# Performance work log

Measured on AMD Instinct MI355X. Metric: run time of the kernel, lower is better.

Reference implementation:

```python
import jax, jax.numpy as jnp
from jax import lax
import numpy as np

D_MODEL = 2048
BATCH = 4
SEQ = 8192
DEPTH = 1

MIX_WIDTH = D_MODEL
NSA_HEAD_DIM = 64
NSA_HEADS = (MIX_WIDTH // 2) // NSA_HEAD_DIM
NSA_KV_HEADS = max(1, NSA_HEADS // 4)
NSA_GROUP = NSA_HEADS // NSA_KV_HEADS
NSA_WIDTH = NSA_HEADS * NSA_HEAD_DIM
NSA_KV_WIDTH = NSA_KV_HEADS * NSA_HEAD_DIM
CMP_LEN = 32
CMP_STRIDE = 16
CMP_HIDDEN = 128
SLC_BLOCK = 64
SLC_TOPK = 16
SLC_LOCAL = 2
WINDOW = 512
NSA_QBLOCK = 64
SLC_FORCE_SCORE = 1e4
NEG_INF = -1e30
RET_HEADS = 8
RET_WIDTH = MIX_WIDTH - NSA_WIDTH
RET_V_DIM = RET_WIDTH // RET_HEADS
RET_QK_DIM = RET_V_DIM
RET_CHUNK = 128
IN_SIZES = (NSA_WIDTH,) + (NSA_KV_WIDTH,) * 6 + (3 * NSA_HEADS, RET_HEADS * RET_QK_DIM, RET_HEADS * RET_QK_DIM, RET_WIDTH, RET_WIDTH)
IN_WIDTH = NSA_WIDTH + 6 * NSA_KV_WIDTH + 3 * NSA_HEADS + 2 * RET_HEADS * RET_QK_DIM + 2 * RET_WIDTH
PEER_HEADS = 8
PEER_N_KEYS = 128
PEER_EXPERTS = PEER_N_KEYS * PEER_N_KEYS
PEER_TOPK = 16
PEER_QUERY_DIM = 256
PEER_CHUNK = 128
EPS = 1e-6


F32 = jnp.float32


def rmsnorm(x, g):
    xf = x.astype(F32)
    y = xf * lax.rsqrt(jnp.mean(xf * xf, axis=-1, keepdims=True) + EPS)
    return (y * g.astype(F32)).astype(x.dtype)


def alibi_slopes(n):
    return jnp.exp2(-8.0 * (jnp.arange(n, dtype=F32) + 1.0) / n)


def split_cols(a, sizes):
    idx = []
    acc = 0
    for s in sizes[:-1]:
        acc += s
        idx.append(acc)
    return jnp.split(a, idx, axis=-1)


def nsa_compress(k, pe, w1, w2, idx):
    B, n_cmp, L = k.shape[0], idx.shape[0], idx.shape[1]
    blk = k[:, idx] + pe[:, None, :]
    blk = jnp.swapaxes(blk, 2, 3).reshape(B, n_cmp, NSA_KV_HEADS, L * NSA_HEAD_DIM)
    out = jax.nn.gelu(blk @ w1) @ w2
    return jnp.swapaxes(out, 1, 2)


def nsa_attention(q, kc, vc, ks, vs, kw, vw, gates, pe_k, pe_v, ck_w1, ck_w2, cv_w1, cv_w2):
    B, S = q.shape[0], q.shape[1]
    G, R, dk, QB = NSA_KV_HEADS, NSA_GROUP, NSA_HEAD_DIM, NSA_QBLOCK
    scale = dk ** -0.5
    dt = q.dtype
    n_cmp = (S - CMP_LEN) // CMP_STRIDE + 1
    cmp_idx = np.arange(n_cmp)[:, None] * CMP_STRIDE + np.arange(CMP_LEN)[None, :]
    cmp_end = jnp.asarray(cmp_idx[:, -1], jnp.int32)
    Kc = nsa_compress(kc, pe_k, ck_w1, ck_w2, cmp_idx)
    Vc = nsa_compress(vc, pe_v, cv_w1, cv_w2, cmp_idx)
    n_slc = S // SLC_BLOCK
    top_n = min(SLC_TOPK, n_slc)
    slc_start = np.arange(n_slc) * SLC_BLOCK
    overlap = jnp.asarray(((cmp_idx[:, :1] < slc_start[None, :] + SLC_BLOCK)
                           & (cmp_idx[:, -1:] >= slc_start[None, :])).astype(np.float32))
    Ks = ks.reshape(B, n_slc, SLC_BLOCK, G, dk).transpose(0, 3, 1, 2, 4)
    Vs = vs.reshape(B, n_slc, SLC_BLOCK, G, dk).transpose(0, 3, 1, 2, 4)
    Kw = jnp.pad(kw, ((0, 0), (WINDOW, 0), (0, 0), (0, 0)))
    Vw = jnp.pad(vw, ((0, 0), (WINDOW, 0), (0, 0), (0, 0)))
    slopes = alibi_slopes(NSA_HEADS).reshape(G, R)[:, :, None, None]
    nqb = S // QB
    qb = q.reshape(B, nqb, QB, G, R, dk).transpose(1, 0, 3, 4, 2, 5)
    gb = gates.reshape(B, nqb, QB, G, R, 3).transpose(1, 0, 3, 4, 2, 5)
    b_ix = jnp.arange(B)[:, None, None, None]
    g_ix = jnp.arange(G)[None, :, None, None]
    blk_ids = jnp.arange(n_slc)
    in_blk = jnp.arange(SLC_BLOCK)
    win_off = jnp.arange(WINDOW + QB)

    def query_block(args):
        i, qi, gi = args
        t = i * QB + jnp.arange(QB)
        d_c = t[:, None] - cmp_end[None, :]
        valid_c = d_c >= 0
        s_c = jnp.einsum('bgrqd,bgnd->bgrqn', qi, Kc).astype(F32) * scale - slopes * d_c.astype(F32)
        p_c = jnp.where(valid_c, jax.nn.softmax(jnp.where(valid_c, s_c, NEG_INF), axis=-1), 0.0)
        o_c = jnp.einsum('bgrqn,bgnd->bgrqd', p_c.astype(dt), Vc)
        imp = jnp.einsum('bgrqn,nm->bgqm', p_c, overlap)
        back = (t // SLC_BLOCK)[:, None] - blk_ids[None, :]
        valid_s = back >= 0
        forced = valid_s & ((blk_ids[None, :] == 0) | (back < SLC_LOCAL))
        imp = jnp.where(forced, SLC_FORCE_SCORE, jnp.where(valid_s, imp, -1.0))
        _, sel = lax.top_k(imp, top_n)
        K_sel = Ks[b_ix, g_ix, sel].reshape(B, G, QB, top_n * SLC_BLOCK, dk)
        V_sel = Vs[b_ix, g_ix, sel].reshape(B, G, QB, top_n * SLC_BLOCK, dk)
        pos_s = (sel[..., None] * SLC_BLOCK + in_blk).reshape(B, G, QB, top_n * SLC_BLOCK)
        d_s = (t[None, None, :, None] - pos_s)[:, :, None]
        s_s = jnp.einsum('bgrqd,bgqkd->bgrqk', qi, K_sel).astype(F32) * scale - slopes * d_s.astype(F32)
        p_s = jax.nn.softmax(jnp.where(d_s >= 0, s_s, NEG_INF), axis=-1)
        o_s = jnp.einsum('bgrqk,bgqkd->bgrqd', p_s.astype(dt), V_sel)
        K_w = lax.dynamic_slice_in_dim(Kw, i * QB, WINDOW + QB, axis=1)
        V_w = lax.dynamic_slice_in_dim(Vw, i * QB, WINDOW + QB, axis=1)
        pos_w = i * QB - WINDOW + win_off
        d_w = t[:, None] - pos_w[None, :]
        valid_w = (d_w >= 0) & (d_w < WINDOW) & (pos_w[None, :] >= 0)
        s_w = jnp.einsum('bgrqd,bkgd->bgrqk', qi, K_w).astype(F32) * scale - slopes * d_w.astype(F32)
        p_w = jax.nn.softmax(jnp.where(valid_w, s_w, NEG_INF), axis=-1)
        o_w = jnp.einsum('bgrqk,bkgd->bgrqd', p_w.astype(dt), V_w)
        gw = jax.nn.sigmoid(gi.astype(F32))
        o = gw[..., 0:1] * o_c + gw[..., 1:2] * o_s + gw[..., 2:3] * o_w
        return o.astype(dt)

    out = lax.map(query_block, (jnp.arange(nqb), qb, gb))
    return out.transpose(1, 0, 4, 2, 3, 5).reshape(B, S, NSA_HEADS, dk)


def retention(q, k, v, gate, g_out):
    B, S = q.shape[0], q.shape[1]
    H, dk, dv, C = RET_HEADS, RET_QK_DIM, RET_V_DIM, RET_CHUNK
    nC = S // C
    dt = q.dtype
    lg = jnp.log1p(-jnp.exp2(-5.0 - jnp.arange(H, dtype=F32)))
    pos = jnp.arange(C, dtype=F32)
    diff = pos[:, None] - pos[None, :]
    intra_decay = jnp.where(diff >= 0, jnp.exp(lg[:, None, None] * jnp.maximum(diff, 0.0)), 0.0)
    k_decay = jnp.exp(lg[:, None] * (C - 1.0 - pos))
    q_decay = jnp.exp(lg[:, None] * (pos + 1.0))
    chunk_decay = jnp.exp(lg * C)

    def to_chunks(a):
        return a.reshape(B, nC, C, H, a.shape[-1]).transpose(0, 3, 1, 2, 4).astype(F32)

    qc = to_chunks(q)
    kc = to_chunks(k) * (dk ** -0.5)
    vc = to_chunks(v)
    att = jnp.einsum('bhncd,bhnsd->bhncs', qc, kc) * intra_decay[:, None]
    o_intra = jnp.einsum('bhncs,bhnse->bhnce', att, vc)
    kv = jnp.einsum('bhncd,bhnce->nbhde', kc * k_decay[:, None, :, None], vc)

    def step(state, kv_n):
        return state * chunk_decay[None, :, None, None] + kv_n, state

    _, r_prev = lax.scan(step, jnp.zeros((B, H, dk, dv), F32), kv)
    o_cross = jnp.einsum('bhncd,nbhde->bhnce', qc * q_decay[:, None, :, None], r_prev)
    o = (o_intra + o_cross).transpose(0, 2, 3, 1, 4).reshape(B, S, H, dv)
    mu = jnp.mean(o, axis=-1, keepdims=True)
    var = jnp.mean(jnp.square(o - mu), axis=-1, keepdims=True)
    y = (o - mu) * lax.rsqrt(var + EPS) * g_out.astype(F32)
    return (jax.nn.silu(gate.astype(F32)) * y.reshape(B, S, H * dv)).astype(dt)


def peer_ffn(h, w_q, sub_keys, w_u, w_v):
    B, S, D = h.shape
    T = B * S
    K = PEER_TOPK
    dt = h.dtype
    hf = h.reshape(T, D)
    q = (hf @ w_q).reshape(T, PEER_HEADS, 2, PEER_QUERY_DIM // 2)
    s_half = jnp.einsum('thpd,hpkd->thpk', q, sub_keys).astype(F32)
    v_half, i_half = lax.top_k(s_half, K)
    cand_s = (v_half[:, :, 0, :, None] + v_half[:, :, 1, None, :]).reshape(T, PEER_HEADS, K * K)
    cand_i = (i_half[:, :, 0, :, None] * PEER_N_KEYS + i_half[:, :, 1, None, :]).reshape(T, PEER_HEADS, K * K)
    top_s, pick = lax.top_k(cand_s, K)
    experts = jnp.take_along_axis(cand_i, pick, axis=-1)
    gates = jax.nn.softmax(top_s, axis=-1)
    n_chunks = T // PEER_CHUNK
    E = PEER_HEADS * K

    def chunk(args):
        hc, ec, gc = args
        a = jnp.einsum('cd,ced->ce', hc, w_u[ec]).astype(F32)
        coef = (gc * jax.nn.gelu(a)).astype(dt)
        return jnp.einsum('ce,ced->cd', coef, w_v[ec])

    out = lax.map(chunk, (hf.reshape(n_chunks, PEER_CHUNK, D),
                          experts.reshape(n_chunks, PEER_CHUNK, E),
                          gates.reshape(n_chunks, PEER_CHUNK, E)))
    return out.reshape(B, S, D).astype(dt)


def setup_inputs(seed: int = 0) -> dict:
    key = jax.random.key(seed)
    ks = jax.random.split(key, 24)
    L = DEPTH

    def nrm(k, shape, s):
        return jax.random.normal(k, shape, F32) * s

    return {
        "x": nrm(ks[0], (BATCH, SEQ, D_MODEL), 1.0),
        "c": nrm(ks[1], (BATCH, D_MODEL), 1.0),
        "w_ada": nrm(ks[2], (L, D_MODEL, 6 * D_MODEL), 0.5 * D_MODEL ** -0.5),
        "b_ada": nrm(ks[3], (L, 6 * D_MODEL), 0.01),
        "g_norm_mix": 1.0 + nrm(ks[4], (L, D_MODEL), 0.02),
        "g_norm_ffn": 1.0 + nrm(ks[5], (L, D_MODEL), 0.02),
        "g_norm_final": 1.0 + nrm(ks[6], (D_MODEL,), 0.02),
        "w_in": nrm(ks[7], (L, D_MODEL, IN_WIDTH), D_MODEL ** -0.5),
        "cmp_pe_k": nrm(ks[8], (L, CMP_LEN, NSA_HEAD_DIM), 0.1),
        "cmp_pe_v": nrm(ks[9], (L, CMP_LEN, NSA_HEAD_DIM), 0.1),
        "cmp_k_w1": nrm(ks[10], (L, CMP_LEN * NSA_HEAD_DIM, CMP_HIDDEN), (CMP_LEN * NSA_HEAD_DIM) ** -0.5),
        "cmp_k_w2": nrm(ks[11], (L, CMP_HIDDEN, NSA_HEAD_DIM), CMP_HIDDEN ** -0.5),
        "cmp_v_w1": nrm(ks[12], (L, CMP_LEN * NSA_HEAD_DIM, CMP_HIDDEN), (CMP_LEN * NSA_HEAD_DIM) ** -0.5),
# ... rest of the reference not shown
```

## Files before the change

### kernel.hip

```cpp
#include <hip/hip_runtime.h>
#include <hip/hip_cooperative_groups.h>
#include <stdint.h>
#include <cstdio>
#include <cstring>
namespace cg = cooperative_groups;

#define DEV __device__ __forceinline__
typedef unsigned short bf16_t;
typedef short bf16x8 __attribute__((ext_vector_type(8)));
typedef float f32x4 __attribute__((ext_vector_type(4)));
typedef unsigned u32x4 __attribute__((ext_vector_type(4)));
typedef unsigned u32x2 __attribute__((ext_vector_type(2)));

constexpr int D = 2048, NB = 4, S = 8192, T = NB * S;
constexpr int LDY = 6784;
constexpr int LDT = T + 192;
constexpr int C_QA = 0, C_KC = 1024, C_VC = 1280, C_KS = 1536, C_VS = 1792, C_KW = 2048, C_VW = 2304,
              C_QR = 2560, C_KR = 3584, C_VR = 4608, C_GR = 5632, C_GA = 6656;
constexpr int R_VS = 0, R_VW = 256, R_KR = 512, R_VR = 1536, NYT = 2560;
constexpr int LDS_BYTES = 73728;
constexpr float LOG2E = 1.4426950408889634f;

struct Params {
  const float *x, *c, *w_ada, *b_ada, *g_mix, *g_ffn, *g_final, *w_in, *pe_k, *pe_v, *ck_w1, *ck_w2, *cv_w1, *cv_w2,
// ... 43 lines not shown
  if (mode == 1) {
    if (n < 2560) sc = n;
    else if (n < 6656) sc = n + 48;
    else if (n < 6704) sc = n - 6656 + 2560;
    else { sc = 0; ok = false; }
  }
#pragma unroll
  for (int i = 0; i < 16; ++i) {
    const int kk = ty + 4 * i;
    tile[kk * 65 + tx] = ok ? src[(size_t)(k0 + kk) * ld_src + sc] : 0.f;
  }
  __syncthreads();
  const int nn = tid >> 2, kc = (tid & 3) * 16;
  unsigned w[8];
#pragma unroll
  for (int j = 0; j < 8; ++j) w[j] = pk_bf16(tile[(kc + 2 * j) * 65 + nn], tile[(kc + 2 * j + 1) * 65 + nn]);
  u32x4* d = (u32x4*)(dst + (size_t)(n0 + nn) * Kdim + k0 + kc);
  d[0] = (u32x4){w[0], w[1], w[2], w[3]};
  d[1] = (u32x4){w[4], w[5], w[6], w[7]};
  __syncthreads();
}

DEV void convert_unit(const float* __restrict__ src, bf16_t* __restrict__ dst, int unit) {
  const int tid = threadIdx.x;
#pragma unroll
  for (int i = 0; i < 4; ++i) {
    const size_t e = (size_t)unit * 8192 + i * 2048 + tid * 8;
    const f32x4 a = *(const f32x4*)(src + e), b = *(const f32x4*)(src + e + 4);
    *(u32x4*)(dst + e) = (u32x4){pk_bf16(a[0], a[1]), pk_bf16(a[2], a[3]), pk_bf16(b[0], b[1]), pk_bf16(b[2], b[3])};
  }
}

typedef float f32x2v __attribute__((ext_vector_type(2)));
DEV unsigned pk4_fp8(float a, float b, float c, float d) {
  int w = __builtin_amdgcn_cvt_pk_fp8_f32(a, b, 0, false);
  w = __builtin_amdgcn_cvt_pk_fp8_f32(c, d, w, true);
  return (unsigned)w;
}
DEV void convert_unit_fp8(const float* __restrict__ src, unsigned char* __restrict__ dst, int unit, float scale) {
  const int tid = threadIdx.x;
#pragma unroll
  for (int i = 0; i < 2; ++i) {
    const size_t e = (size_t)unit * 8192 + i * 4096 + tid * 16;
    f32x4 a[4];
#pragma unroll
    for (int j = 0; j < 4; ++j) a[j] = *(const f32x4*)(src + e + 4 * j) * scale;
    *(u32x4*)(dst + e) = (u32x4){pk4_fp8(a[0][0], a[0][1], a[0][2], a[0][3]), pk4_fp8(a[1][0], a[1][1], a[1][2], a[1][3]),
                                 pk4_fp8(a[2][0], a[2][1], a[2][2], a[2][3]), pk4_fp8(a[3][0], a[3][1], a[3][2], a[3][3])};
  }
}
constexpr float U8_SCALE = 64.0f, V8_SCALE = 4.0f;

DEV void phase0(const Params& p, char* lds) {
  float* fl = (float*)lds;
  const int tid = threadIdx.x;
  constexpr int U_MOD = 768, U_WIN = 106 * 32, U_W1 = 128, U_W2 = 4, U_CB = 32;
  constexpr int TOT = U_MOD + U_WIN + U_W1 + U_W2 + U_CB;
  for (int u0 = blockIdx.x; u0 < TOT; u0 += gridDim.x) {
    int u = u0;
    if (u < U_MOD) {
      const int colblk = u % 48, ks = u / 48;
      for (int i = tid; i < 512; i += 256) {
        const int b = i >> 7, k = i & 127;
        const float cv = p.c[b * D + ks * 128 + k];
        fl[i] = cv * sigmoidf_(cv);
      }
      __syncthreads();
      const int col = colblk * 256 + tid;
      float a0 = 0, a1 = 0, a2 = 0, a3 = 0;
      const float* wp = p.w_ada + (size_t)(ks * 128) * 12288 + col;
#pragma unroll 8
      for (int k = 0; k < 128; ++k) {
        const float w = wp[(size_t)k * 12288];
        a0 += fl[k] * w; a1 += fl[128 + k] * w; a2 += fl[256 + k] * w; a3 += fl[384 + k] * w;
      }
      float* mp = p.mod_part + (size_t)ks * 4 * 12288 + col;
      mp[0] = a0; mp[12288] = a1; mp[2 * 12288] = a2; mp[3 * 12288] = a3;
      __syncthreads();
      continue;
    }
    u -= U_MOD;
    if (u < U_WIN) { transpose_tile(p.w_in, 6704, 1, p.WinT, 2048, (u >> 5) * 64, (u & 31) * 64, fl); continue; }
    u -= U_WIN;
    if (u < U_W1) {
      const int kv = u >> 6, r = u & 63;
      transpose_tile(kv ? p.cv_w1 : p.ck_w1, 128, 0, p.w1T + (size_t)kv * 128 * 2048, 2048, (r >> 5) * 64, (r & 31) * 64, fl);
      continue;
    }
    u -= U_W1;
    if (u < U_W2) {
      const int kv = u >> 1, r = u & 1;
      transpose_tile(kv ? p.cv_w2 : p.ck_w2, 64, 0, p.w2T + (size_t)kv * 64 * 128, 128, 0, r * 64, fl);
      continue;
    }
    u -= U_W2;
    if (u < U_CB) {
      const int kv = u >> 4, ks = u & 15, j = tid & 127, half = tid >> 7;
      const float* pe = kv ? p.pe_v : p.pe_k;
      const float* w1 = kv ? p.cv_w1 : p.ck_w1;
      const int i0 = ks * 128 + half * 64;
      float a = 0.f;
#pragma unroll 8
      for (int i = 0; i < 64; ++i) a += pe[i0 + i] * w1[(size_t)(i0 + i) * 128 + j];
      p.cbias[(kv * 32 + ks * 2 + half) * 128 + j] = a;
      continue;
    }
  }
}

DEV void phase1(const Params& p) {
  const int tid = threadIdx.x;
  for (int u = blockIdx.x; u < 192; u += gridDim.x) {
    const int idx = u * 256 + tid;
    const int col = idx % 12288;
    float a = p.b_ada[col];
#pragma unroll
    for (int ks = 0; ks < 16; ++ks) a += p.mod_part[(size_t)ks * 4 * 12288 + idx];
    p.mod[idx] = a;
  }
}

DEV void rms_mod_phase(const float* __restrict__ xin, const float* __restrict__ g, const float* __restrict__ mod, int shift_idx,
                       int scale_idx, bf16_t* __restrict__ dst) {
  const int lane = threadIdx.x & 63, wid = threadIdx.x >> 6;
  for (int u = blockIdx.x; u < T / 4; u += gridDim.x) {
    const int tok = u * 4 + wid, b = tok / S;
    const float* xr = xin + (size_t)tok * D;
    f32x4 v[8];
    float ss = 0.f;
#pragma unroll
    for (int i = 0; i < 8; ++i) {
      v[i] = *(const f32x4*)(xr + i * 256 + lane * 4);
      ss += v[i][0] * v[i][0] + v[i][1] * v[i][1] + v[i][2] * v[i][2] + v[i][3] * v[i][3];
    }
    ss = wave_sum(ss);
    const float rstd = rsqrtf(ss * (1.0f / D) + 1e-6f);
    const float* sh = mod + (size_t)b * 12288 + shift_idx * D;
    const float* sc = mod + (size_t)b * 12288 + scale_idx * D;
#pragma unroll
    for (int i = 0; i < 8; ++i) {
      const int col = i * 256 + lane * 4;
      const f32x4 gg = *(const f32x4*)(g + col), s1 = *(const f32x4*)(sc + col), s0 = *(const f32x4*)(sh + col);
      float y[4];
#pragma unroll
      for (int j = 0; j < 4; ++j) y[j] = v[i][j] * rstd * gg[j] * (1.0f + s1[j]) + s0[j];
      *(u32x2*)(dst + (size_t)tok * D + col) = (u32x2){pk_bf16(y[0], y[1]), pk_bf16(y[2], y[3])};
    }
  }
}

constexpr int GL = 72;
template <class Epi>
DEV void gemm_phase(const bf16_t* __restrict__ A, const bf16_t* __restrict__ Bt, int M, int N, int K, char* lds, const Epi& epi,
                    int panel_blocks = 0, unsigned* panel_cnt = nullptr) {
  bf16_t* sbuf = (bf16_t*)lds;
  const int ntn = N / 128, ntm = M / 128, nk = K / 64;
  const int xcd = blockIdx.x & 7, jb = blockIdx.x >> 3, bpx = (gridDim.x + 7 - xcd) >> 3;
  const int nsgn = (ntn + 7) >> 3, nsuper = (ntm >> 3) * nsgn;
  const int niter = panel_blocks > 0 ? ((int)blockIdx.x < panel_blocks ? (ntm * ntn - (int)blockIdx.x + panel_blocks - 1) / panel_blocks : 0)
                                     : ((nsuper - xcd + 7) >> 3) * (jb < 64 ? (64 - jb + bpx - 1) / bpx : 0);
  const int npb = jb < 64 ? (64 - jb + bpx - 1) / bpx : 0;
  for (int it = 0; it < niter; ++it) {
    int tm, tn;
    if (panel_blocks > 0) { const int i = (int)blockIdx.x + it * panel_blocks; tm = i / ntn; tn = i - tm * ntn; }
    else {
      const int sidx = xcd + 8 * (it / npb), jj = jb + bpx * (it % npb);
      tm = (sidx / nsgn) * 8 + (jj >> 3); tn = (sidx % nsgn) * 8 + (jj & 7);
      if (tn >= ntn) continue;
    }
    const int tid = opaque_tid(), lane = tid & 63, wid = tid >> 6, wm = wid >> 1, wn = wid & 1, lr = lane & 15, quad = lane >> 4;
    const int srow = tid >> 3, skc = (tid & 7) * 8;
    const bf16_t* Ag = A + (size_t)(tm * 128 + srow) * K + skc;
    const bf16_t* Bg = Bt + (size_t)(tn * 128 + srow) * K + skc;
    f32x4 acc[4][4];
#pragma unroll
    for (int i = 0; i < 4; ++i)
#pragma unroll
      for (int j = 0; j < 4; ++j) acc[i][j] = (f32x4){0.f, 0.f, 0.f, 0.f};
    u32x4 xa[4], xb[4], ya[4], yb[4];
#define G_LOAD(ra, rb, kt) do { _Pragma("unroll") for (int i = 0; i < 4; ++i) { \
      ra[i] = *(const u32x4*)(Ag + (size_t)(32 * i) * K + (kt) * 64); rb[i] = *(const u32x4*)(Bg + (size_t)(32 * i) * K + (kt) * 64); } } while (0)
#define G_STORE(ra, rb, buf) do { bf16_t* nA_ = sbuf + (buf) * (256 * GL); _Pragma("unroll") for (int i = 0; i < 4; ++i) { \
      *(u32x4*)(nA_ + (srow + 32 * i) * GL + skc) = ra[i]; *(u32x4*)(nA_ + 128 * GL + (srow + 32 * i) * GL + skc) = rb[i]; } } while (0)
#define G_COMPUTE(buf) do { const bf16_t* cA = sbuf + (buf) * (256 * GL); const bf16_t* cB = cA + 128 * GL; \
      _Pragma("unroll") for (int ks = 0; ks < 2; ++ks) { bf16x8 af[4], bfr[4]; \
        _Pragma("unroll") for (int i = 0; i < 4; ++i) { af[i] = ld8(cA + (wm * 64 + i * 16 + lr) * GL + ks * 32 + quad * 8); \
                                                      bfr[i] = ld8(cB + (wn * 64 + i * 16 + lr) * GL + ks * 32 + quad * 8); } \
        _Pragma("unroll") for (int i = 0; i < 4; ++i) _Pragma("unroll") for (int j = 0; j < 4; ++j) acc[i][j] = mfma16(af[i], bfr[j], acc[i][j]); \
        __builtin_amdgcn_sched_barrier(0); } } while (0)
    G_LOAD(xa, xb, 0);
    G_STORE(xa, xb, 0);
    G_LOAD(xa, xb, 1);
    G_LOAD(ya, yb, 2);
    __syncthreads();
    for (int kt = 0; kt < nk; kt += 2) {
      G_COMPUTE(0);
      G_STORE(xa, xb, 1);
      if (kt + 3 < nk) G_LOAD(xa, xb, kt + 3);
      __syncthreads();
      G_COMPUTE(1);
      if (kt + 2 < nk) G_STORE(ya, yb, 0);
      if (kt + 4 < nk) G_LOAD(ya, yb, kt + 4);
      __syncthreads();
    }
#undef G_LOAD
#undef G_STORE
#undef G_COMPUTE
    float* sC = (float*)lds;
    if (epi.rowmajor(tn)) {
#pragma unroll
      for (int i = 0; i < 4; ++i)
#pragma unroll
        for (int j = 0; j < 4; ++j)
#pragma unroll
          for (int r = 0; r < 4; ++r) sC[(wm * 64 + i * 16 + quad * 4 + r) * 132 + wn * 64 + j * 16 + lr] = acc[i][j][r];
      __syncthreads();
      epi(tm, tn, sC);
      __syncthreads();
    }
    if (epi.transposed(tn)) {
#pragma unroll
      for (int i = 0; i < 4; ++i)
#pragma unroll
        for (int j = 0; j < 4; ++j) *(f32x4*)(sC + (wn * 64 + j * 16 + lr) * 132 + wm * 64 + i * 16 + quad * 4) = acc[i][j];
      __syncthreads();
      epi.store_t(tm, tn, sC);
      __syncthreads();
    }
    if (panel_blocks > 0) {
      asm volatile("s_waitcnt vmcnt(0)" ::: "memory");
      __syncthreads();
      if (threadIdx.x == 0) {
        __builtin_amdgcn_fence(__ATOMIC_RELEASE, "agent");
        asm volatile("s_waitcnt vmcnt(0)" ::: "memory");
        __hip_atomic_fetch_add(panel_cnt + 16 * tm, 1u, __ATOMIC_RELAXED, __HIP_MEMORY_SCOPE_AGENT);
      }
    }
  }
}

struct Epi1 {
  bf16_t* Y; bf16_t* YT;
  DEV bool rowmajor(int tn) const { return !((tn == 14 || tn == 15) || (tn == 18 || tn == 19) || (tn >= 36 && tn < 44)); }
  DEV bool transposed(int tn) const { return (tn == 14 || tn == 15) || (tn == 18 || tn == 19) || (tn >= 28 && tn < 44); }
  DEV void operator()(int tm, int tn, const float* sC) const {
    const int tid = threadIdx.x;
#pragma unroll
    for (int i = 0; i < 8; ++i) {
      const int idx = tid + 256 * i, row = idx >> 4, c8 = idx & 15;
      const f32x4 a = *(const f32x4*)(sC + row * 132 + c8 * 8), b = *(const f32x4*)(sC + row * 132 + c8 * 8 + 4);
      *(u32x4*)(Y + (size_t)(tm * 128 + row) * LDY + tn * 128 + c8 * 8) =
          (u32x4){pk_bf16(a[0], a[1]), pk_bf16(a[2], a[3]), pk_bf16(b[0], b[1]), pk_bf16(b[2], b[3])};
    }
  }
  DEV void store_t(int tm, int tn, const float* sCT) const {
    const int tid = threadIdx.x;
    int r0;
    if (tn == 14 || tn == 15) r0 = R_VS + (tn - 14) * 128;
    else if (tn == 18 || tn == 19) r0 = R_VW + (tn - 18) * 128;
    else if (tn < 36) r0 = R_KR + (tn - 28) * 128;
    else r0 = R_VR + (tn - 36) * 128;
#pragma unroll
    for (int i = 0; i < 8; ++i) {
      const int idx = tid + 256 * i, col = idx >> 4, ch = idx & 15;
      const f32x4 a = *(const f32x4*)(sCT + col * 132 + ch * 8), b = *(const f32x4*)(sCT + col * 132 + ch * 8 + 4);
      *(u32x4*)(YT + (size_t)(r0 + col) * LDT + tm * 128 + ch * 8) =
          (u32x4){pk_bf16(a[0], a[1]), pk_bf16(a[2], a[3]), pk_bf16(b[0], b[1]), pk_bf16(b[2], b[3])};
    }
  }
};
struct Epi2 {
  const float* x; const float* mod; float* X1;
  DEV bool rowmajor(int) const { return true; }
  DEV bool transposed(int) const { return false; }
  DEV void store_t(int, int, const float*) const {}
  DEV void operator()(int tm, int tn, const float* sC) const {
    const int tid = threadIdx.x, b = (tm * 128) / S;
#pragma unroll
    for (int i = 0; i < 16; ++i) {
      const int idx = tid + 256 * i, row = idx >> 5, c4 = idx & 31;
      const f32x4 v = *(const f32x4*)(sC + row * 132 + c4 * 4);
      const size_t t = (size_t)tm * 128 + row;
      const int col = tn * 128 + c4 * 4;
      const f32x4 xi = *(const f32x4*)(x + t * D + col), gt = *(const f32x4*)(mod + (size_t)b * 12288 + 2 * D + col);
      *(f32x4*)(X1 + t * D + col) = xi + gt * v;
    }
  }
};
struct Epi3 {
  bf16_t* Q;
  DEV bool rowmajor(int) const { return true; }
  DEV bool transposed(int) const { return false; }
  DEV void store_t(int, int, const float*) const {}
  DEV void operator()(int tm, int tn, const float* sC) const {
    const int tid = threadIdx.x;
#pragma unroll
    for (int i = 0; i < 8; ++i) {
      const int idx = tid + 256 * i, row = idx >> 4, c8 = idx & 15;
      const f32x4 a = *(const f32x4*)(sC + row * 132 + c8 * 8), b = *(const f32x4*)(sC + row * 132 + c8 * 8 + 4);
      *(u32x4*)(Q + (size_t)(tm * 128 + row) * D + tn * 128 + c8 * 8) =
          (u32x4){pk_bf16(a[0], a[1]), pk_bf16(a[2], a[3]), pk_bf16(b[0], b[1]), pk_bf16(b[2], b[3])};
    }
  }
};

DEV float ret_lg2(int h) { return log1pf(-ex2(-5.0f - (float)h)) * LOG2E; }

DEV void ret_state_unit(const Params& p, int u) {
  const int tid_ = opaque_tid(), lane = tid_ & 63, w = tid_ >> 6, lr = lane & 15, quad = lane >> 4;
  const int es = u & 7, h = (u >> 3) & 7, b = u >> 6;
  const float lg2 = ret_lg2(h);
  const float cd = ex2(lg2 * 128.0f);
  const float kscale = 0.08838834764831845f;
  f32x4 st[2];
  st[0] = (f32x4){0.f, 0.f, 0.f, 0.f}; st[1] = st[0];
  const bf16_t* vrow = p.YT + (size_t)(R_VR + h * 128 + es * 16 + lr) * LDT + (size_t)b * S + quad * 8;
  const bf16_t* krow0 = p.YT + (size_t)(R_KR + h * 128 + w * 32 + lr) * LDT + (size_t)b * S + quad * 8;
// ... 504 lines not shown
        lds_v(f, tb, lr, quad);
        {
          const bool full = 16 * (n0 + 63) + 31 <= t0;
          if (full) cmp_scores(s, n0, t0, lr, quad, c1, slope2, true); else cmp_scores(s, n0, t0, lr, quad, c1, slope2, false);
        }
        bf16x8 pb[NQT][2];
#pragma unroll
        for (int nt = 0; nt < NQT; ++nt) {
          const float mref = fmaxf(m1[nt], -1e20f);
          float pv[4][4];
#pragma unroll
          for (int mt = 0; mt < 4; ++mt) {
#pragma unroll
            for (int r = 0; r < 4; ++r) pv[mt][r] = ex2(s[mt][nt][r] - mref) * il1[nt];
            const int msel = (n0 + mt * 16 + quad * 4) >> 2;
            const float s4 = (pv[mt][0] + pv[mt][1]) + (pv[mt][2] + pv[mt][3]);
            float* ip = imp + (nt * 16 + lr) * 129 + msel;
            if (s4 != 0.f) {
              atomicAdd(ip, s4);
              if (msel + 1 < 128 && pv[mt][3] != 0.f) atomicAdd(ip + 1, pv[mt][3]);
            }
          }
#pragma unroll
          for (int hf = 0; hf < 2; ++hf)
            pb[nt][hf] = as_bf8((u32x4){pk_bf16(pv[2 * hf][0], pv[2 * hf][1]), pk_bf16(pv[2 * hf][2], pv[2 * hf][3]),
                                        pk_bf16(pv[2 * hf + 1][0], pv[2 * hf + 1][1]), pk_bf16(pv[2 * hf + 1][2], pv[2 * hf + 1][3])});
        }
        pv_tile(st, f, pb);
      });
  }
  {
    unsigned um0 = 0, um1 = 0, um2 = 0, um3 = 0;
    for (int qi = 0; qi < 8; ++qi) {
      const int q = w * 8 + qi;
      unsigned key[2];
#pragma unroll
      for (int j = 0; j < 2; ++j) {
        const int m = lane + 64 * j;
        const float v = imp[q * 129 + m];
        unsigned k = (__float_as_uint(v) & 0xffffff80u) + 0x80u + (unsigned)(127 - m);
        if (m == 0 || m == qb || m + 1 == qb) k = 0x7f000000u + (unsigned)(127 - m);
        if (m > qb) k = 0u;
        key[j] = k;
      }
      unsigned thr = 0u;
#pragma unroll 1
      for (int bit = 30; bit >= 0; --bit) {
        const unsigned cand = thr | (1u << bit);
        const int cnt = __popcll(__ballot(key[0] >= cand)) + __popcll(__ballot(key[1] >= cand));
        if (cnt >= 16) thr = cand;
      }
      const bool sel0 = key[0] >= thr && key[0] != 0u, sel1 = key[1] >= thr && key[1] != 0u;
      const unsigned long long b0 = __ballot(sel0), b1 = __ballot(sel1);
      const unsigned w0 = (unsigned)b0, w1 = (unsigned)(b0 >> 32), w2 = (unsigned)b1, w3 = (unsigned)(b1 >> 32);
      if (lane == 0) { selmask[q * 4 + 0] = w0; selmask[q * 4 + 1] = w1; selmask[q * 4 + 2] = w2; selmask[q * 4 + 3] = w3; }
      um0 |= w0; um1 |= w1; um2 |= w2; um3 |= w3;
    }
    if (lane == 0) { atomicOr(&unionm[0], um0); atomicOr(&unionm[1], um1); atomicOr(&unionm[2], um2); atomicOr(&unionm[3], um3); }
  }
  __syncthreads();
#pragma unroll
  for (int nt = 0; nt < NQT; ++nt) {
    const float g0 = gate(nt, 0);
#pragma unroll
    for (int dt = 0; dt < 4; ++dt)
#pragma unroll
      for (int r = 0; r < 4; ++r) stash[((dt * NQT + nt) * 4 + r) * 256 + tid] = g0 * st.o[dt][nt][r];
  }

  attn_reset(st);
  {
    TileSrc ts;
    ts.kbase = p.Y + tokbase * LDY + C_KS + g * 64; ts.krs = LDY;
    ts.vbase = p.YT + (size_t)(R_VS + g * 64) * LDT + tokbase; ts.vrs = LDT;
    const unsigned u0 = unionm[0], u1 = unionm[1], u2 = unionm[2], u3 = unionm[3];
    int wd = 0;
    unsigned um = u0;
    tile_loop<true>(lds, tid, ts,
      [&]() -> int {
        for (;;) {
          while (um == 0u && wd < 3) { ++wd; um = wd == 1 ? u1 : (wd == 2 ? u2 : u3); }
          if (um == 0u) return -1;
          const int bit = __builtin_ctz(um);
          um &= um - 1;
          const int pos = (wd * 32 + bit) * 64;
          if ((float)(t0 - pos - 63) <= skipd_g) return pos;
        }
      },
      [&](int pos0, const bf16_t* tb) {
        if ((float)(t0 - pos0 - 63) > skipd) return;
        const int m = pos0 >> 6;
        unsigned selbit[NQT];
#pragma unroll
        for (int nt = 0; nt < NQT; ++nt) selbit[nt] = (selmask[(nt * 16 + lr) * 4 + (m >> 5)] >> (m & 31)) & 1u;
        attn_tile(st, qf, tb, pos0 - t0, lr, selbit, 1 << 30, m >= qb, c1, slope2, quad);
      });
  }
#pragma unroll
  for (int nt = 0; nt < NQT; ++nt) {
    float l = st.l[nt];
    l += __shfl_xor(l, 16); l += __shfl_xor(l, 32);
    const float f = gate(nt, 1) / l;
#pragma unroll
    for (int dt = 0; dt < 4; ++dt)
#pragma unroll
      for (int r = 0; r < 4; ++r) stash[((dt * NQT + nt) * 4 + r) * 256 + tid] += f * st.o[dt][nt][r];
  }
  attn_reset(st);
  {
    unsigned one[NQT];
#pragma unroll
    for (int nt = 0; nt < NQT; ++nt) one[nt] = 1u;
    int pstart = (t0 - 512) & ~63;
    if (pstart < 0) pstart = 0;
    TileSrc ts;
    ts.kbase = p.Y + tokbase * LDY + C_KW + g * 64; ts.krs = LDY;
    ts.vbase = p.YT + (size_t)(R_VW + g * 64) * LDT + tokbase; ts.vrs = LDT;
    int pp = pstart;
    tile_loop<true>(lds, tid, ts, [&]() -> int { const int r = pp < t0 + 32 ? pp : -1; pp += 64; return r; },
      [&](int pos0, const bf16_t* tb) {
        const int rel0 = pos0 - t0;
        if ((float)(-rel0 - 63) > skipd) return;
        attn_tile(st, qf, tb, rel0, lr, one, 511, !(rel0 + 63 <= 0 && rel0 >= 31 - 511), c1, slope2, quad);
      });
  }
#pragma unroll
  for (int nt = 0; nt < NQT; ++nt) {
    float l = st.l[nt];
    l += __shfl_xor(l, 16); l += __shfl_xor(l, 32);
    const float f = gate(nt, 2) / l;
    float ss = 0.f;
#pragma unroll
    for (int dt = 0; dt < 4; ++dt)
#pragma unroll
      for (int r = 0; r < 4; ++r) {
        const float v = stash[((dt * NQT + nt) * 4 + r) * 256 + tid] + f * st.o[dt][nt][r];
        st.o[dt][nt][r] = v;
        ss += v * v;
      }
    ss += __shfl_xor(ss, 16); ss += __shfl_xor(ss, 32);
    const float rstd = rsqrtf(ss * (1.0f / 64.0f) + 1e-6f);
#pragma unroll
    for (int dt = 0; dt < 4; ++dt) {
      const int d = dt * 16 + quad * 4;
      const f32x4 gn = *(const f32x4*)(p.g_nsa + h * 64 + d);
      *(u32x2*)(p.Omix + (tokbase + tq0 + nt * 16) * D + h * 64 + d) =
          (u32x2){pk_bf16(st.o[dt][nt][0] * rstd * gn[0], st.o[dt][nt][1] * rstd * gn[1]),
                  pk_bf16(st.o[dt][nt][2] * rstd * gn[2], st.o[dt][nt][3] * rstd * gn[3])};
    }
  }
  __syncthreads();
}

DEV void phase5(const Params& p, char* lds) {
  const int G = gridDim.x, bid = blockIdx.x;
  for (int r = 0; r * G < 6144; ++r) {
    const int v = r * G + ((r & 1) ? G - 1 - bid : bid);
    if (v >= 6144) continue;
    const int step = v / 24, within = v - step * 24;
    if (within < 16) {
      const int u = ((within >> 2) << 10) | ((within & 3) << 8) | (255 - step);
      nsa_unit(p, u, lds);
#if defined(REPU) && REPU == 1
      nsa_unit(p, u, lds);
#endif
    } else {
      ret_out_unit(p, step * 8 + (within - 16));
    }
  }
}

DEV int order_key(float v, int idx) {
  int bits = __float_as_int(v);
  bits ^= (bits >> 31) & 0x7fffffff;
  return (bits & ~0x7f) | (127 - idx);
}
DEV float key_val(int key) {
  int bits = key & ~0x7f;
  bits ^= (bits >> 31) & 0x7fffffff;
  return __int_as_float(bits);
}

DEV void peer_unit(const Params& p, int u, char* lds) {
  const int tid = opaque_tid(), lane = tid & 63, w = tid >> 6, lr = lane & 15, quad = lane >> 4;
  const int t0 = u * 16;
  int* sc = (int*)lds;
  int* tk = (int*)(lds + 16384);
  float* cval = (float*)(lds + 18432);
  int* exi = (int*)(lds + 22528);
  float* exg = (float*)(lds + 30720);
  for (int h = 0; h < 8; ++h) {
    {
      const int pp = w >> 1, nt0 = (w & 1) * 4;
      bf16x8 af[4];
#pragma unroll
      for (int ks = 0; ks < 4; ++ks) af[ks] = ld8(p.Qp + (size_t)(t0 + lr) * D + h * 256 + pp * 128 + ks * 32 + quad * 8);
#pragma unroll
      for (int nn = 0; nn < 4; ++nn) {
        const int nt = nt0 + nn;
        f32x4 acc = (f32x4){0.f, 0.f, 0.f, 0.f};
#pragma unroll
        for (int ks = 0; ks < 4; ++ks)
          acc = mfma16(af[ks], ld8(p.SK + ((size_t)((h * 2 + pp) * 128 + nt * 16 + lr)) * 128 + ks * 32 + quad * 8), acc);
#pragma unroll
        for (int r = 0; r < 4; ++r) sc[(pp * 16 + quad * 4 + r) * 128 + nt * 16 + lr] = order_key(acc[r], nt * 16 + lr);
      }
    }
    __syncthreads();
    for (int rr = 0; rr < 8; rr += 2) {
      const int rowA = w * 8 + rr, rowB = rowA + 1;
      const int a0 = sc[rowA * 128 + lane], a1 = sc[rowA * 128 + 64 + lane], b0 = sc[rowB * 128 + lane], b1 = sc[rowB * 128 + 64 + lane];
      const unsigned ua0 = (unsigned)a0 ^ 0x80000000u, ua1 = (unsigned)a1 ^ 0x80000000u, ub0 = (unsigned)b0 ^ 0x80000000u, ub1 = (unsigned)b1 ^ 0x80000000u;
      unsigned thA = 0u, thB = 0u;
#pragma unroll 1
      for (int bit = 31; bit >= 0; --bit) {
        const unsigned cA = thA | (1u << bit), cB = thB | (1u << bit);
        const int nA = __popcll(__ballot(ua0 >= cA)) + __popcll(__ballot(ua1 >= cA));
        const int nB = __popcll(__ballot(ub0 >= cB)) + __popcll(__ballot(ub1 >= cB));
        if (nA >= 16) thA = cA;
        if (nB >= 16) thB = cB;
      }
      const unsigned long long lt = (1ull << lane) - 1ull;
      {
        const unsigned long long m0 = __ballot(ua0 >= thA), m1 = __ballot(ua1 >= thA);
        if (ua0 >= thA) tk[rowA * 16 + __popcll(m0 & lt)] = a0;
        if (ua1 >= thA) tk[rowA * 16 + __popcll(m0) + __popcll(m1 & lt)] = a1;
      }
      {
        const unsigned long long m0 = __ballot(ub0 >= thB), m1 = __ballot(ub1 >= thB);
        if (ub0 >= thB) tk[rowB * 16 + __popcll(m0 & lt)] = b0;
        if (ub1 >= thB) tk[rowB * 16 + __popcll(m0) + __popcll(m1 & lt)] = b1;
      }
      if (lane < 32) {
        const int row = lane < 16 ? rowA : rowB, me = lane & 15;
        const int4 q0 = *(const int4*)(tk + row * 16), q1 = *(const int4*)(tk + row * 16 + 4), q2 = *(const int4*)(tk + row * 16 + 8), q3 = *(const int4*)(tk + row * 16 + 12);
        const int mine = tk[row * 16 + me];
        const int rank = (q0.x > mine) + (q0.y > mine) + (q0.z > mine) + (q0.w > mine) + (q1.x > mine) + (q1.y > mine) + (q1.z > mine) + (q1.w > mine) +
                         (q2.x > mine) + (q2.y > mine) + (q2.z > mine) + (q2.w > mine) + (q3.x > mine) + (q3.y > mine) + (q3.z > mine) + (q3.w > mine);
        tk[row * 16 + rank] = mine;
      }
    }
    __syncthreads();
    for (int tt = 0; tt < 4; ++tt) {
      const int tok = w * 4 + tt;
      int a = -1, bq = 0;
      {
        int c = lane;
        if (c < 16) { a = 0; bq = c; }
        else if (c < 24) { a = 1; bq = c - 16; }
        else if (c < 29) { a = 2; bq = c - 24; }
        else if (c < 33) { a = 3; bq = c - 29; }
        else if (c < 36) { a = 4; bq = c - 33; }
        else if (c < 38) { a = 5; bq = c - 36; }
        else if (c < 40) { a = 6; bq = c - 38; }
        else if (c < 42) { a = 7; bq = c - 40; }
        else if (c < 50) { a = c - 34; bq = 0; }
      }
      const bool act = a >= 0;
      const int ka = tk[(0 * 16 + tok) * 16 + (act ? a : 0)], kb = tk[(1 * 16 + tok) * 16 + bq];
      const float myv = act ? key_val(ka) + key_val(kb) : -3.0e38f;
      float* cv = cval + tok * 64;
      cv[lane] = myv;
      int rank = 0;
      for (int j = 0; j < 50; ++j) {
        const float vj = cv[j];
        rank += (vj > myv) || (vj == myv && j < lane);
      }
      float mx = act && rank == 0 ? myv : -3.0e38f;
#pragma unroll
      for (int o = 32; o >= 1; o >>= 1) mx = fmaxf(mx, __shfl_xor(mx, o));
      const bool win = act && rank < 16;
      const float ev = win ? __expf(myv - mx) : 0.f;
      const float sum = wave_sum(ev);
      if (win) {
        const int i0 = 127 - (ka & 0x7f), i1 = 127 - (kb & 0x7f);
        exi[tok * 128 + h * 16 + rank] = i0 * 128 + i1;
        exg[tok * 128 + h * 16 + rank] = ev / sum;
      }
    }
    __syncthreads();
  }
  for (int tt = 0; tt < 4; ++tt) {
    const int tok = w * 4 + tt;
    const size_t gt = (size_t)t0 + tok;
    const int b = (int)(gt / S);
    float hf[32];
#pragma unroll
    for (int i = 0; i < 2; ++i)
#pragma unroll
      for (int hh = 0; hh < 2; ++hh) {
        const u32x4 hv = *(const u32x4*)(p.H2 + gt * D + (i * 64 + lane) * 16 + hh * 8);
#pragma unroll
        for (int j = 0; j < 4; ++j) { hf[i * 16 + hh * 8 + 2 * j] = bf_lo(hv[j]); hf[i * 16 + hh * 8 + 2 * j + 1] = bf_hi(hv[j]); }
      }
    auto load_rows = [&](u32x4 (&r)[8], const unsigned char* base, int e0) {
#pragma unroll
      for (int k = 0; k < 4; ++k) {
        const unsigned char* rp = base + (size_t)exi[tok * 128 + e0 + k] * D + lane * 16;
        r[2 * k] = *(const u32x4*)rp; r[2 * k + 1] = *(const u32x4*)(rp + 1024);
      }
    };
    auto dot_rows = [&](const u32x4 (&r)[8], int e0) {
      float sv[4];
#pragma unroll
      for (int k = 0; k < 4; ++k) {
        float sa = 0.f, sb = 0.f;
#pragma unroll
        for (int j = 0; j < 4; ++j) {
          const f32x2v a0 = __builtin_amdgcn_cvt_pk_f32_fp8((int)r[2 * k][j], false), a1 = __builtin_amdgcn_cvt_pk_f32_fp8((int)r[2 * k][j], true);
          const f32x2v b0 = __builtin_amdgcn_cvt_pk_f32_fp8((int)r[2 * k + 1][j], false), b1 = __builtin_amdgcn_cvt_pk_f32_fp8((int)r[2 * k + 1][j], true);
          sa += a0[0] * hf[j * 4 + 0] + a0[1] * hf[j * 4 + 1] + a1[0] * hf[j * 4 + 2] + a1[1] * hf[j * 4 + 3];
          sb += b0[0] * hf[16 + j * 4 + 0] + b0[1] * hf[16 + j * 4 + 1] + b1[0] * hf[16 + j * 4 + 2] + b1[1] * hf[16 + j * 4 + 3];
        }
        sv[k] = sa + sb;
      }
      float r2[2], r1;
      const bool h32 = (lane & 32) != 0, h16 = (lane & 16) != 0;
#pragma unroll
      for (int k = 0; k < 2; ++k) { const float mine = h32 ? sv[k + 2] : sv[k], oth = h32 ? sv[k] : sv[k + 2]; r2[k] = mine + __shfl_xor(oth, 32); }
      { const float mine = h16 ? r2[1] : r2[0], oth = h16 ? r2[0] : r2[1]; r1 = mine + __shfl_xor(oth, 16); }
      r1 += __shfl_xor(r1, 8); r1 += __shfl_xor(r1, 4); r1 += __shfl_xor(r1, 2); r1 += __shfl_xor(r1, 1);
      if ((lane & 15) == 0) {
        const int k = (h32 ? 2 : 0) + (h16 ? 1 : 0);
        const int ei = tok * 128 + e0 + k;
        exg[ei] = exg[ei] * gelu_tanh(r1 * (1.0f / U8_SCALE)) * (1.0f / V8_SCALE);
      }
    };
    u32x4 ra[8], rb[8];
    load_rows(ra, p.U8, 0);
#pragma unroll 1
    for (int e0 = 0; e0 < 128; e0 += 8) {
      load_rows(rb, p.U8, e0 + 4);
      dot_rows(ra, e0);
      load_rows(ra, p.U8, e0 + 8 < 128 ? e0 + 8 : 124);
      dot_rows(rb, e0 + 4);
    }
    float oacc[32];
#pragma unroll
    for (int i = 0; i < 32; ++i) oacc[i] = 0.f;
    auto acc_rows = [&](const u32x4 (&r)[8], int e0) {
#pragma unroll
      for (int k = 0; k < 4; ++k) {
        const float coef = exg[tok * 128 + e0 + k];
#pragma unroll
        for (int j = 0; j < 4; ++j) {
          const f32x2v a0 = __builtin_amdgcn_cvt_pk_f32_fp8((int)r[2 * k][j], false), a1 = __builtin_amdgcn_cvt_pk_f32_fp8((int)r[2 * k][j], true);
          const f32x2v b0 = __builtin_amdgcn_cvt_pk_f32_fp8((int)r[2 * k + 1][j], false), b1 = __builtin_amdgcn_cvt_pk_f32_fp8((int)r[2 * k + 1][j], true);
          oacc[j * 4 + 0] += coef * a0[0]; oacc[j * 4 + 1] += coef * a0[1]; oacc[j * 4 + 2] += coef * a1[0]; oacc[j * 4 + 3] += coef * a1[1];
          oacc[16 + j * 4 + 0] += coef * b0[0]; oacc[16 + j * 4 + 1] += coef * b0[1]; oacc[16 + j * 4 + 2] += coef * b1[0]; oacc[16 + j * 4 + 3] += coef * b1[1];
        }
      }
    };
    load_rows(ra, p.V8, 0);
#pragma unroll 1
    for (int e0 = 0; e0 < 128; e0 += 8) {
      load_rows(rb, p.V8, e0 + 4);
      acc_rows(ra, e0);
      load_rows(ra, p.V8, e0 + 8 < 128 ? e0 + 8 : 124);
      acc_rows(rb, e0 + 4);
    }
    const float* g2 = p.mod + (size_t)b * 12288 + 5 * D;
    float ss = 0.f;
#pragma unroll
    for (int i = 0; i < 2; ++i)
#pragma unroll
      for (int q4 = 0; q4 < 4; ++q4) {
        const int col = (i * 64 + lane) * 16 + q4 * 4;
        const f32x4 x1 = *(const f32x4*)(p.X1 + gt * D + col), gg = *(const f32x4*)(g2 + col);
#pragma unroll
        for (int j = 0; j < 4; ++j) {
          const float v = x1[j] + gg[j] * oacc[i * 16 + q4 * 4 + j];
          oacc[i * 16 + q4 * 4 + j] = v;
          ss += v * v;
        }
      }
    ss = wave_sum(ss);
    const float rstd = rsqrtf(ss * (1.0f / D) + 1e-6f);
#pragma unroll
    for (int i = 0; i < 2; ++i)
#pragma unroll
      for (int q4 = 0; q4 < 4; ++q4) {
        const int col = (i * 64 + lane) * 16 + q4 * 4;
        const f32x4 gf = *(const f32x4*)(p.g_final + col);
        f32x4 o;
#pragma unroll
        for (int j = 0; j < 4; ++j) o[j] = oacc[i * 16 + q4 * 4 + j] * rstd * gf[j];
        *(f32x4*)(p.out + gt * D + col) = o;
      }
  }
  __syncthreads();
}

DEV void phase9(const Params& p, char* lds) {
  for (int u = blockIdx.x; u < T / 16; u += gridDim.x) peer_unit(p, u, lds);
}
DEV void phase9_dynamic(const Params& p, char* lds, unsigned* unit_cnt, unsigned* panel_cnt) {
  int* slot = (int*)(lds + LDS_BYTES - 16);
  for (;;) {
    __syncthreads();
    if (threadIdx.x == 0) {
      const int u = (int)__hip_atomic_fetch_add(unit_cnt, 1u, __ATOMIC_RELAXED, __HIP_MEMORY_SCOPE_AGENT);
      if (u < T / 16) {
        while (__hip_atomic_load(panel_cnt + 16 * (u >> 3), __ATOMIC_RELAXED, __HIP_MEMORY_SCOPE_AGENT) < 16u) __builtin_amdgcn_s_sleep(8);
        __builtin_amdgcn_fence(__ATOMIC_ACQUIRE, "agent");
        asm volatile("s_waitcnt vmcnt(0)" ::: "memory");
      }
      *slot = u;
    }
    __syncthreads();
    const int u = *slot;
    if (u >= T / 16) break;
    peer_unit(p, u, lds);
  }
}

DEV void gbar(unsigned* bar, unsigned& gen) {
  asm volatile("s_waitcnt vmcnt(0) lgkmcnt(0)" ::: "memory");
  __syncthreads();
  gen += 1u;
  if (threadIdx.x == 0) {
    __builtin_amdgcn_fence(__ATOMIC_RELEASE, "agent");
    asm volatile("s_waitcnt vmcnt(0)" ::: "memory");
    const unsigned G = gridDim.x, bidx = blockIdx.x;
    if ((G & 63u) == 0u) {
      const unsigned x = bidx & 7u, j = bidx >> 3, n2 = G >> 6;
      unsigned* c1 = bar + 64 * (x * 8 + (j >> 3));
      unsigned* c2 = bar + 64 * (64 + x);
      unsigned* c3 = bar + 64 * 72;
      unsigned* flag = bar + 64 * (73 + x);
      if (__hip_atomic_fetch_add(c1, 1u, __ATOMIC_RELAXED, __HIP_MEMORY_SCOPE_AGENT) + 1u == gen * 8u)
        if (__hip_atomic_fetch_add(c2, 1u, __ATOMIC_RELAXED, __HIP_MEMORY_SCOPE_AGENT) + 1u == gen * n2)
          if (__hip_atomic_fetch_add(c3, 1u, __ATOMIC_RELAXED, __HIP_MEMORY_SCOPE_AGENT) + 1u == gen * 8u)
            for (unsigned k = 0; k < 8u; ++k) __hip_atomic_store(bar + 64 * (73 + k), gen, __ATOMIC_RELAXED, __HIP_MEMORY_SCOPE_AGENT);
      while (__hip_atomic_load(flag, __ATOMIC_RELAXED, __HIP_MEMORY_SCOPE_AGENT) < gen) __builtin_amdgcn_s_sleep(2);
    } else {
      unsigned* c = bar + 64 * 72;
      __hip_atomic_fetch_add(c, 1u, __ATOMIC_RELAXED, __HIP_MEMORY_SCOPE_AGENT);
      while (__hip_atomic_load(c, __ATOMIC_RELAXED, __HIP_MEMORY_SCOPE_AGENT) < gen * G) __builtin_amdgcn_s_sleep(2);
    }
    __builtin_amdgcn_fence(__ATOMIC_ACQUIRE, "agent");
    asm volatile("s_waitcnt vmcnt(0)" ::: "memory");
  }
  __syncthreads();
}

__global__ void __launch_bounds__(256, 2) mega(Params p_unused) {
  __shared__ __attribute__((aligned(16))) char lds[LDS_BYTES];
  cg::grid_group grid = cg::this_grid();
  const Params& p = *(const Params*)__builtin_amdgcn_kernarg_segment_ptr();
  const int lo = p.ph_lo, hi = p.ph_hi;
  unsigned gen = 0u;
  if (hi > lo) grid.sync();
#ifndef ONLY
#define ONLY -1
#endif
#ifndef REP
#define REP -1
#endif
#define PH_ON(n) ((ONLY < 0 || ONLY == (n)) && lo <= (n) && (n) <= hi)
#define RP(n) for (int rep_ = 0; rep_ < ((REP == (n)) ? 2 : 1); ++rep_)
#define SYNC_AFTER(n) if (lo <= (n) && (n) < hi) gbar(p.bar, gen);
  if (PH_ON(0)) RP(0) phase0(p, lds);
  SYNC_AFTER(0)
  if (PH_ON(1)) phase1(p);
  SYNC_AFTER(1)
  if (PH_ON(2)) RP(2) rms_mod_phase(p.x, p.g_mix, p.mod, 0, 1, p.H);
  SYNC_AFTER(2)
  if (PH_ON(3)) RP(3) { Epi1 e{p.Y, p.YT}; gemm_phase(p.H, p.WinT, T, LDY, D, lds, e); conv_drain(p, lds); }
  SYNC_AFTER(3)
  if (PH_ON(4)) RP(4) phase4(p, lds);
  SYNC_AFTER(4)
  if (PH_ON(5)) RP(5) phase5(p, lds);
  SYNC_AFTER(5)
  if (PH_ON(6)) RP(6) { Epi2 e{p.x, p.mod, p.X1}; gemm_phase(p.Omix, p.WoutT, T, D, D, lds, e); }
  SYNC_AFTER(6)
  if (PH_ON(7)) RP(7) rms_mod_phase(p.X1, p.g_ffn, p.mod, 3, 4, p.H2);
  SYNC_AFTER(7)
  if (PH_ON(8)) {
    Epi3 e{p.Qp};
    unsigned* panel_cnt = p.bar + 8192;
    gemm_phase(p.H2, p.WqT, T, D, D, lds, e, (int)gridDim.x >= 256 ? 128 : (int)gridDim.x, panel_cnt);
    phase9_dynamic(p, lds, p.bar + 64 * 101, panel_cnt);
  }
}

extern "C" void kernel_launch(void* const* d_in, const int* in_sizes, int n_in, void* d_out, int out_size, void* d_ws, size_t ws_size,
                              hipStream_t stream) {
  static int grid_blocks = 0;
  if (!grid_blocks) {
    int dev = 0, cus = 0, per_cu = 0;
    (void)hipGetDevice(&dev);
    (void)hipDeviceGetAttribute(&cus, hipDeviceAttributeMultiprocessorCount, dev);
    (void)hipOccupancyMaxActiveBlocksPerMultiprocessor(&per_cu, mega, 256, 0);
    if (per_cu < 1) per_cu = 1;
    if (per_cu > 2) per_cu = 2;
    grid_blocks = cus * per_cu;
  }
  Params p;
  memset(&p, 0, sizeof(p));
  const float* const* in = (const float* const*)d_in;
  p.x = in[0]; p.c = in[1]; p.w_ada = in[2]; p.b_ada = in[3]; p.g_mix = in[4]; p.g_ffn = in[5]; p.g_final = in[6]; p.w_in = in[7];
  p.pe_k = in[8]; p.pe_v = in[9]; p.ck_w1 = in[10]; p.ck_w2 = in[11]; p.cv_w1 = in[12]; p.cv_w2 = in[13]; p.g_nsa = in[14];
  p.g_ret = in[15]; p.w_out = in[16]; p.w_q = in[17]; p.sub_keys = in[18]; p.peer_u = in[19]; p.peer_v = in[20];
  p.out = (float*)d_out;
  char* ws = (char*)d_ws;
  size_t off = 0;
  auto take = [&](size_t bytes) { char* r = ws + off; off += (bytes + 255) & ~(size_t)255; return r; };
  p.bar = (unsigned*)take(65536);
  p.mod_part = (float*)take((size_t)16 * 4 * 12288 * 4);
  p.mod = (float*)take((size_t)4 * 12288 * 4);
  p.cbias = (float*)take((size_t)2 * 32 * 128 * 4);
  p.WinT = (bf16_t*)take((size_t)LDY * 2048 * 2);
  p.WoutT = (bf16_t*)take((size_t)2048 * 2048 * 2);
  p.WqT = (bf16_t*)take((size_t)2048 * 2048 * 2);
  p.SK = (bf16_t*)take((size_t)8 * 2 * 128 * 128 * 2);
  p.U8 = (unsigned char*)take((size_t)16384 * 2048);
  p.V8 = (unsigned char*)take((size_t)16384 * 2048);
  p.w1T = (bf16_t*)take((size_t)2 * 128 * 2048 * 2);
  p.w2T = (bf16_t*)take((size_t)2 * 64 * 128 * 2);
  p.Kc = (bf16_t*)take((size_t)16 * 512 * 64 * 2);
  p.VcT = (bf16_t*)take((size_t)16 * 64 * 512 * 2);
  p.RT = (bf16_t*)take((size_t)32 * 64 * 16384 * 2);
  p.H = (bf16_t*)take((size_t)T * D * 2);
  p.Omix = p.H;
  p.Y = (bf16_t*)take((size_t)T * LDY * 2);
  p.X1 = (float*)p.Y;
  p.H2 = (bf16_t*)((char*)p.Y + (size_t)T * D * 4);
  p.YT = (bf16_t*)take((size_t)NYT * LDT * 2);
  p.Qp = p.YT;
  if (off > ws_size) fprintf(stderr, "workspace too small: need %zu have %zu\n", off, ws_size);
  p.ph_lo = 0; p.ph_hi = 9;
  (void)hipMemsetAsync(p.bar, 0, 65536, stream);
  void* args[] = {&p};
  hipError_t e = hipLaunchCooperativeKernel((void*)mega, dim3(grid_blocks), dim3(256), args, 0, stream);
  if (e != hipSuccess) fprintf(stderr, "cooperative launch failed: %s (grid %d)\n", hipGetErrorString(e), grid_blocks);
}
```

Measured before the change: 6.277 ms.

## Overlap output-projection GEMM with mixer phase via per-chunk readiness counters

Removes the grid barrier between the attention/retention output phase and the output projection GEMM. When the grid has at least 512 blocks, 64 blocks are reserved to claim GEMM tiles dynamically through an atomic counter. Each claimed tile spin-waits until all 24 producer units for its 128-row chunk have published through release fences. Producer work is remapped so chunks finish in the order the GEMM consumes them, and X1 is moved into the output buffer so the GEMM cannot overwrite Y while producers still read it. The costs are fewer producer blocks, spin-wait latency, and added atomic and fence traffic.

```diff
diff --git a/kernel.hip b/kernel.hip
--- a/kernel.hip
+++ b/kernel.hip
@@ -219,7 +219,8 @@
 constexpr int GL = 72;
 template <class Epi>
 DEV void gemm_phase(const bf16_t* __restrict__ A, const bf16_t* __restrict__ Bt, int M, int N, int K, char* lds, const Epi& epi,
-                    int panel_blocks = 0, unsigned* panel_cnt = nullptr) {
+                    int panel_blocks = 0, unsigned* panel_cnt = nullptr, unsigned* claim_cnt = nullptr, unsigned* ready_cnt = nullptr,
+                    unsigned ready_need = 0u) {
   bf16_t* sbuf = (bf16_t*)lds;
   const int ntn = N / 128, ntm = M / 128, nk = K / 64;
   const int xcd = blockIdx.x & 7, jb = blockIdx.x >> 3, bpx = (gridDim.x + 7 - xcd) >> 3;
@@ -227,9 +228,27 @@
   const int niter = panel_blocks > 0 ? ((int)blockIdx.x < panel_blocks ? (ntm * ntn - (int)blockIdx.x + panel_blocks - 1) / panel_blocks : 0)
                                      : ((nsuper - xcd + 7) >> 3) * (jb < 64 ? (64 - jb + bpx - 1) / bpx : 0);
   const int npb = jb < 64 ? (64 - jb + bpx - 1) / bpx : 0;
-  for (int it = 0; it < niter; ++it) {
+  for (int it = 0; claim_cnt != nullptr || it < niter; ++it) {
     int tm, tn;
-    if (panel_blocks > 0) { const int i = (int)blockIdx.x + it * panel_blocks; tm = i / ntn; tn = i - tm * ntn; }
+    if (claim_cnt != nullptr) {
+      int* slot = (int*)(lds + LDS_BYTES - 16);
+      __syncthreads();
+      if (threadIdx.x == 0) {
+        const int i = (int)__hip_atomic_fetch_add(claim_cnt, 1u, __ATOMIC_RELAXED, __HIP_MEMORY_SCOPE_AGENT);
+        if (i < ntm * ntn) {
+          const int k = i / ntn, tmw = (k & 3) * 64 + (63 - (k >> 2));
+          while (__hip_atomic_load(ready_cnt + 16 * tmw, __ATOMIC_RELAXED, __HIP_MEMORY_SCOPE_AGENT) < ready_need) __builtin_amdgcn_s_sleep(8);
+          __builtin_amdgcn_fence(__ATOMIC_ACQUIRE, "agent");
+          asm volatile("s_waitcnt vmcnt(0)" ::: "memory");
+        }
+        *slot = i;
+      }
+      __syncthreads();
+      const int i = *slot;
+      if (i >= ntm * ntn) break;
+      const int k = i / ntn;
+      tm = (k & 3) * 64 + (63 - (k >> 2)); tn = i - k * ntn;
+    } else if (panel_blocks > 0) { const int i = (int)blockIdx.x + it * panel_blocks; tm = i / ntn; tn = i - tm * ntn; }
     else {
       const int sidx = xcd + 8 * (it / npb), jj = jb + bpx * (it % npb);
       tm = (sidx / nsgn) * 8 + (jj >> 3); tn = (sidx % nsgn) * 8 + (jj & 7);
@@ -1040,20 +1059,30 @@
   __syncthreads();
 }
 
-DEV void phase5(const Params& p, char* lds) {
-  const int G = gridDim.x, bid = blockIdx.x;
-  for (int r = 0; r * G < 6144; ++r) {
-    const int v = r * G + ((r & 1) ? G - 1 - bid : bid);
+DEV void publish_unit(unsigned* cnt) {
+  asm volatile("s_waitcnt vmcnt(0)" ::: "memory");
+  __syncthreads();
+  if (threadIdx.x == 0) {
+    __builtin_amdgcn_fence(__ATOMIC_RELEASE, "agent");
+    asm volatile("s_waitcnt vmcnt(0)" ::: "memory");
+    __hip_atomic_fetch_add(cnt, 1u, __ATOMIC_RELAXED, __HIP_MEMORY_SCOPE_AGENT);
+  }
+}
+DEV void phase5(const Params& p, char* lds, int GP, unsigned* ready_cnt) {
+  const int bid = blockIdx.x;
+  if (bid >= GP) return;
+  for (int r = 0; r * GP < 6144; ++r) {
+    const int v = r * GP + ((r & 1) ? GP - 1 - bid : bid);
     if (v >= 6144) continue;
-    const int step = v / 24, within = v - step * 24;
+    const int step = v / 24, within = v - step * 24, q32 = 255 - step, chunk = q32 >> 2;
     if (within < 16) {
-      const int u = ((within >> 2) << 10) | ((within & 3) << 8) | (255 - step);
-      nsa_unit(p, u, lds);
-#if defined(REPU) && REPU == 1
-      nsa_unit(p, u, lds);
-#endif
+      const int bb = within >> 2;
+      nsa_unit(p, (bb << 10) | ((within & 3) << 8) | q32, lds);
+      publish_unit(ready_cnt + 16 * (bb * 64 + chunk));
     } else {
-      ret_out_unit(p, step * 8 + (within - 16));
+      const int j = (step & 3) * 8 + (within - 16), bb = j >> 3, hh = j & 7;
+      ret_out_unit(p, (bb << 9) | (hh << 6) | chunk);
+      publish_unit(ready_cnt + 16 * (bb * 64 + chunk));
     }
   }
 }
@@ -1358,9 +1387,13 @@
   SYNC_AFTER(3)
   if (PH_ON(4)) RP(4) phase4(p, lds);
   SYNC_AFTER(4)
-  if (PH_ON(5)) RP(5) phase5(p, lds);
-  SYNC_AFTER(5)
-  if (PH_ON(6)) RP(6) { Epi2 e{p.x, p.mod, p.X1}; gemm_phase(p.Omix, p.WoutT, T, D, D, lds, e); }
+  if (PH_ON(5)) {
+    const int G = gridDim.x, NC = G >= 512 ? 64 : 0;
+    unsigned* ready = p.bar + 12288;
+    phase5(p, lds, G - NC, ready);
+    Epi2 e{p.x, p.mod, p.X1};
+    gemm_phase(p.Omix, p.WoutT, T, D, D, lds, e, 0, nullptr, p.bar + 64 * 102, ready, 24u);
+  }
   SYNC_AFTER(6)
   if (PH_ON(7)) RP(7) rms_mod_phase(p.X1, p.g_ffn, p.mod, 3, 4, p.H2);
   SYNC_AFTER(7)
@@ -1412,8 +1445,8 @@
   p.H = (bf16_t*)take((size_t)T * D * 2);
   p.Omix = p.H;
   p.Y = (bf16_t*)take((size_t)T * LDY * 2);
-  p.X1 = (float*)p.Y;
-  p.H2 = (bf16_t*)((char*)p.Y + (size_t)T * D * 4);
+  p.X1 = (float*)d_out;
+  p.H2 = (bf16_t*)p.Y;
   p.YT = (bf16_t*)take((size_t)NYT * LDT * 2);
   p.Qp = p.YT;
   if (off > ws_size) fprintf(stderr, "workspace too small: need %zu have %zu\n", off, ws_size);
```

Measured after the change: 6.229 ms. No clear change (-0.8%).
